# Kernel optimization log

Measured on AMD Instinct MI355X. Metric: run time of the kernel, lower is better.

Reference implementation:

```python
import math, functools
import numpy as np
import jax
import jax.numpy as jnp
from jax import lax

D_MODEL = 1024
BATCH = 2
SEQ = 8192
DEPTH = 2
DEC_BATCH = 128
DEC_SEQ = 4
PAST_LEN = 2048
PAGE_SIZE = 128

MIX_WIDTH = D_MODEL // 2
N_BRANCH = 3
NSA_HEADS = 8
NSA_HD = MIX_WIDTH // NSA_HEADS
NSA_KV = 2
NSA_GRP = NSA_HEADS // NSA_KV
CMP_LEN = 32
CMP_STRIDE = 16
CMP_HIDDEN = 64
SEL_LEN = 64
SEL_TOPK = 16
WINDOW = 512
Q_BLOCK = 128
FORCE_BONUS = 1000.0
GDN_HEADS = 4
GDN_HD = MIX_WIDTH // GDN_HEADS
CONV_W = 4
GDN_CHUNK = 64
RET_HEADS = 4
RET_HD = MIX_WIDTH // RET_HEADS
RET_CHUNK = 128
ROPE_BASE = 10000.0
D_FF = 4 * D_MODEL
PLE_DIM = 256
EPS = 1e-6
NEG = -1e30
IN_SIZES = (NSA_HEADS * NSA_HD, 6 * NSA_KV * NSA_HD, 3 * NSA_HEADS,
            3 * MIX_WIDTH, GDN_HEADS, GDN_HEADS, MIX_WIDTH,
            3 * MIX_WIDTH, MIX_WIDTH, N_BRANCH * D_MODEL)
IN_COLS = sum(IN_SIZES)


def rmsnorm(x, g):
    xf = x.astype(jnp.float32)
    y = xf * lax.rsqrt(jnp.mean(xf * xf, axis=-1, keepdims=True) + EPS)
    return (y * g.astype(jnp.float32)).astype(x.dtype)


def l2norm(x):
    return x * lax.rsqrt(jnp.sum(x * x, axis=-1, keepdims=True) + EPS)


def masked_softmax(s, mask):
    s = jnp.where(mask, s.astype(jnp.float32), NEG)
    return jax.nn.softmax(s, axis=-1) * jnp.any(mask, axis=-1, keepdims=True)


def to_chunks(x, c):
    b, t = x.shape[:2]
    x = x.reshape(b, t // c, c, *x.shape[2:])
    return jnp.swapaxes(jnp.moveaxis(x, 1, 0), 2, 3)


def from_chunks(x):
    x = jnp.moveaxis(jnp.swapaxes(x, 2, 3), 0, 1)
    return x.reshape(x.shape[0], -1, *x.shape[3:])


def rotary(x, pos):
    half = x.shape[-1] // 2
    inv = ROPE_BASE ** (-jnp.linspace(0.0, 1.0, half, dtype=jnp.float32))
    ang = pos.astype(jnp.float32)[:, None] * inv[None, :]
    cos = jnp.cos(ang)[None, :, None, :]
    sin = jnp.sin(ang)[None, :, None, :]
    xf = x.astype(jnp.float32)
    x1, x2 = xf[..., :half], xf[..., half:]
    return jnp.concatenate([x1 * cos - x2 * sin, x2 * cos + x1 * sin], axis=-1)


def compress(k, pe, w1, w2):
    b, t = k.shape[:2]
    nsub = t // CMP_STRIDE
    sub = k[:, :nsub * CMP_STRIDE].reshape(b, nsub, CMP_STRIDE, NSA_KV, NSA_HD)
    blocks = jnp.concatenate([sub[:, :-1], sub[:, 1:]], axis=2) + pe[:, None, :]
    flat = jnp.swapaxes(blocks, 2, 3).reshape(b, nsub - 1, NSA_KV, CMP_LEN * NSA_HD)
    return jax.nn.gelu(flat @ w1) @ w2


def nsa_core(q, q_pos, kc, vc, ks, vs, kw, vw, kw_pos, g):
    bsz, tq = q.shape[:2]
    scale = NSA_HD ** -0.5
    qg = q.reshape(bsz, tq, NSA_KV, NSA_GRP, NSA_HD)
    nc, ns = kc.shape[1], ks.shape[1]
    c_start = jnp.arange(nc) * CMP_STRIDE
    m_c = (c_start[None, :] + CMP_LEN - 1) <= q_pos[:, None]
    p_c = masked_softmax(jnp.einsum('btgjd,bngd->btgjn', qg, kc) * scale, m_c[None, :, None, None, :])
    o_c = jnp.einsum('btgjn,bngd->btgjd', p_c.astype(vc.dtype), vc)
    blk = jnp.arange(ns)
    overlap = ((c_start[:, None] < (blk[None, :] + 1) * SEL_LEN)
               & (blk[None, :] * SEL_LEN < c_start[:, None] + CMP_LEN)).astype(jnp.float32)
    imp = jnp.einsum('btgn,ns->btgs', jnp.sum(p_c, axis=3), overlap)
    valid = blk[None, :] * SEL_LEN <= q_pos[:, None]
    cur = q_pos[:, None] // SEL_LEN
    forced = (blk[None, :] == 0) | (blk[None, :] == cur) | (blk[None, :] == cur - 1)
    score = jnp.where(valid[None, :, None, :], imp + jnp.where(forced, FORCE_BONUS, 0.0)[None, :, None, :], NEG)
    _, idx = lax.top_k(score, min(SEL_TOPK, ns))
    sel_ok = jnp.take_along_axis(jnp.broadcast_to(valid[None, :, None, :], score.shape), idx, axis=-1)
    bi = jnp.arange(bsz)[:, None, None, None]
    gi = jnp.arange(NSA_KV)[None, None, :, None]
    kb = ks[bi, idx, :, gi, :]
    vb = vs[bi, idx, :, gi, :]
    kpos = idx[..., None] * SEL_LEN + jnp.arange(SEL_LEN)
    m_s = sel_ok[..., None] & (kpos <= q_pos[None, :, None, None, None])
    s_s = jnp.einsum('btgjd,btgkld->btgjkl', qg, kb) * scale
    p_s = masked_softmax(s_s.reshape(bsz, tq, NSA_KV, NSA_GRP, -1), m_s.reshape(bsz, tq, NSA_KV, 1, -1))
    o_s = jnp.einsum('btgjkl,btgkld->btgjd', p_s.reshape(s_s.shape).astype(vb.dtype), vb)
    m_w = ((kw_pos[None, :] <= q_pos[:, None]) & (kw_pos[None, :] > q_pos[:, None] - WINDOW)
           & (kw_pos[None, :] >= 0))
    p_w = masked_softmax(jnp.einsum('btgjd,bwgd->btgjw', qg, kw) * scale, m_w[None, :, None, None, :])
    o_w = jnp.einsum('btgjw,bwgd->btgjd', p_w.astype(vw.dtype), vw)
    gg = g.reshape(bsz, tq, NSA_KV, NSA_GRP, 3)
    o = gg[..., 0:1] * o_c + gg[..., 1:2] * o_s + gg[..., 2:3] * o_w
    return o.reshape(bsz, tq, NSA_HEADS * NSA_HD)


def nsa_prompt(q, kv, kvw, g, cmp_pe, cmp_w1, cmp_w2):
    bsz, t = q.shape[:2]
    kc = compress(kv[:, :, 0], cmp_pe[0], cmp_w1[0], cmp_w2[0])
    vc = compress(kv[:, :, 1], cmp_pe[1], cmp_w1[1], cmp_w2[1])
    ks = kv[:, :, 2].reshape(bsz, t // SEL_LEN, SEL_LEN, NSA_KV, NSA_HD)
    vs = kv[:, :, 3].reshape(bsz, t // SEL_LEN, SEL_LEN, NSA_KV, NSA_HD)
    win_pad = jnp.pad(kvw, ((0, 0), (WINDOW, 0), (0, 0), (0, 0), (0, 0)))
    span = WINDOW + Q_BLOCK

    def one_block(blk):
        s0 = blk * Q_BLOCK
        qb = lax.dynamic_slice_in_dim(q, s0, Q_BLOCK, axis=1)
        gb = lax.dynamic_slice_in_dim(g, s0, Q_BLOCK, axis=1)
        wb = lax.dynamic_slice_in_dim(win_pad, s0, span, axis=1)
        q_pos = s0 + jnp.arange(Q_BLOCK)
        kw_pos = s0 - WINDOW + jnp.arange(span)
        return nsa_core(qb, q_pos, kc, vc, ks, vs, wb[:, :, 0], wb[:, :, 1], kw_pos, gb)

    out = lax.map(one_block, jnp.arange(t // Q_BLOCK))
    out = jnp.moveaxis(out, 0, 1).reshape(bsz, t, NSA_HEADS * NSA_HD)
    return out, kv, kvw[:, t - min(WINDOW, t):]


def nsa_sample(q, kv, kvw, g, cache_kv, page_table, cache_win, cmp_pe, cmp_w1, cmp_w2):
    bsz, t = q.shape[:2]
    past = cache_kv[page_table].reshape(bsz, -1, 4, NSA_KV, NSA_HD).astype(kv.dtype)
    full = jnp.concatenate([past, kv], axis=1)
    tk = full.shape[1]
    kc = compress(full[:, :, 0], cmp_pe[0], cmp_w1[0], cmp_w2[0])
    vc = compress(full[:, :, 1], cmp_pe[1], cmp_w1[1], cmp_w2[1])
    ns = -(-tk // SEL_LEN)
    sel = jnp.pad(full[:, :, 2:4], ((0, 0), (0, ns * SEL_LEN - tk), (0, 0), (0, 0), (0, 0)))
    sel = sel.reshape(bsz, ns, SEL_LEN, 2, NSA_KV, NSA_HD)
    win = jnp.concatenate([cache_win.astype(kvw.dtype), kvw], axis=1)
    wk = cache_win.shape[1]
    kw_pos = PAST_LEN - wk + jnp.arange(wk + t)
    q_pos = PAST_LEN + jnp.arange(t)
    out = nsa_core(q, q_pos, kc, vc, sel[:, :, :, 0], sel[:, :, :, 1], win[:, :, 0], win[:, :, 1], kw_pos, g)
    return out, kv, win[:, win.shape[1] - min(WINDOW, tk):]


def causal_conv(x, prev, w):
    t = x.shape[1]
    xp = jnp.concatenate([prev.astype(x.dtype), x], axis=1)
    y = sum(xp[:, j:j + t] * w[j] for j in range(CONV_W))
    return y, xp[:, t:]


def gated_delta(q, k, v, beta, g, s0):
    c = GDN_CHUNK if q.shape[1] % GDN_CHUNK == 0 else q.shape[1]
    incl = jnp.tril(jnp.ones((c, c), bool))
    strict = jnp.tril(jnp.ones((c, c), bool), -1)
    eye = jnp.eye(c, dtype=jnp.float32)

    def step(s, inp):
        qc, kc, vc, bc, gc = inp
        gcum = jnp.cumsum(gc, axis=-1)
        diff = gcum[..., :, None] - gcum[..., None, :]
        decay = jnp.where(incl, jnp.exp(jnp.where(incl, diff, 0.0)), 0.0)
        a = jnp.where(strict, jnp.einsum('bhik,bhjk->bhij', kc, kc) * decay * bc[..., :, None], 0.0)
        rhs = jnp.concatenate([vc * bc[..., None], kc * (bc * jnp.exp(gcum))[..., None]], axis=-1)
        sol = lax.linalg.triangular_solve(eye + a, rhs, left_side=True, lower=True, unit_diagonal=True)
        u, w = sol[..., :GDN_HD], sol[..., GDN_HD:]
        v_new = u - jnp.einsum('bhik,bhkv->bhiv', w, s)
        qk = jnp.einsum('bhik,bhjk->bhij', qc, kc) * decay
        o = (jnp.einsum('bhik,bhkv->bhiv', qc * jnp.exp(gcum)[..., None], s)
             + jnp.einsum('bhij,bhjv->bhiv', qk, v_new))
        glast = gcum[..., -1:]
        s = s * jnp.exp(glast)[..., None] + jnp.einsum('bhjk,bhjv->bhkv', kc * jnp.exp(glast - gcum)[..., None], v_new)
        return s, o

    s, o = lax.scan(step, s0, tuple(to_chunks(a_, c) for a_ in (q, k, v, beta, g)))
    return from_chunks(o), s


def gdn_branch(qkv, a_in, b_in, z, conv_prev, s0, conv_w, a_log, dt_bias, norm_g):
    bsz, t, _ = qkv.shape
    y, conv_state = causal_conv(qkv, conv_prev, conv_w)
    y = jax.nn.silu(y).astype(jnp.float32)
    q, k, v = jnp.split(y, 3, axis=-1)
    shp = (bsz, t, GDN_HEADS, GDN_HD)
    q = l2norm(q.reshape(shp)) * (GDN_HD ** -0.5)
    k = l2norm(k.reshape(shp))
    v = v.reshape(shp)
    beta = jax.nn.sigmoid(b_in.astype(jnp.float32))
    g = -jnp.exp(a_log.astype(jnp.float32)) * jax.nn.softplus(a_in.astype(jnp.float32) + dt_bias.astype(jnp.float32))
    o, s = gated_delta(q, k, v, beta, g, s0.astype(jnp.float32))
    o = rmsnorm(o, norm_g) * jax.nn.silu(z.astype(jnp.float32).reshape(shp))
    return o.reshape(bsz, t, MIX_WIDTH).astype(qkv.dtype), conv_state, s


def retention(qkv, gate, pos, s0):
# ... rest of the reference not shown
```

## Files before the change

kernel.hip:

```cpp
#include <hip/hip_runtime.h>
#include <cstdio>
#include <cstdint>
namespace pg8 {
#define PG8_LAS __attribute__((address_space(3)))
typedef unsigned short bf16_t;
typedef short bf16x8 __attribute__((ext_vector_type(8)));
typedef float f32x4 __attribute__((ext_vector_type(4)));
typedef unsigned u32x4 __attribute__((ext_vector_type(4)));
constexpr int BM = 256, BK = 64, HALF = 128, HTB = HALF * BK * 2  , STAGE_BYTES = 8 * HTB, NXCD = 8, WGM = 8;

__host__ __device__ __forceinline__ int lds_byte(int r, int c) { const int st = (r >> 4) * 2 + (c >> 5), rr = r & 15, cc = c & 31, ob = rr * 64 + cc * 2; return st * 1024 + (ob ^ (((ob >> 9) & 1) << 5)); }
__host__ __device__ __forceinline__ void stage_rc(int b, int& R, int& C) { const int st = b / 1024, sb = b % 1024, swz = sb ^ (((sb >> 9) & 1) << 5); R = (st >> 1) * 16 + swz / 64; C = (st & 1) * 32 + (swz % 64) / 2; }
__host__ __device__ __forceinline__ int perm32(int rho) { const int n = rho >> 4, i = rho & 15; return 8 * (i >> 2) + 4 * n + (i & 3); }

struct Unit { int pm, pn; };
struct Gemm { const bf16_t* A; const bf16_t* Bt; int M, N, K; int lda, ldb; int a_shift, a_off; };

struct StaticOrder {
    int nM, nN, nwg, G, c;
    __host__ __device__ void init(int M, int N, int G_, int c_) { nM = M / BM; nN = N / BM; nwg = nM * nN; G = G_; c = c_; }
    __host__ __device__ bool next(int i, Unit& u) const {
        const long L = (long)i * G + c; if (L >= nwg) return false;
        int wgid = (int)L; { const int q = nwg / NXCD, r = nwg % NXCD, xcd = wgid % NXCD, off = wgid / NXCD; wgid = (xcd < r ? xcd * (q + 1) : r * (q + 1) + (xcd - r) * q) + off; }
        const int nig = WGM * nN, gid = wgid / nig, fm = gid * WGM, gsz = (nM - fm) < WGM ? (nM - fm) : WGM;
// ... 115 lines not shown
#undef PG8_SA
#undef PG8_SB
#undef PG8_STAGE
#undef PG8_LDA
#undef PG8_LDB
#undef PG8_MMA
#undef PG8_WAIT_V
#undef PG8_WAIT_L
#undef PG8_BAR
#undef PG8_SCHED
}
}
#define DI __device__ __forceinline__
#define GAS __attribute__((address_space(1)))
#define LAS __attribute__((address_space(3)))
typedef unsigned short bf16;
typedef unsigned v4u __attribute__((ext_vector_type(4)));
typedef unsigned v2u __attribute__((ext_vector_type(2)));
typedef float f32x4 __attribute__((ext_vector_type(4)));
typedef float f32x2 __attribute__((ext_vector_type(2)));
typedef short bf16x8 __attribute__((ext_vector_type(8)));
typedef short s16x4 __attribute__((ext_vector_type(4)));
typedef GAS unsigned gu32;

constexpr int DM = 1024, TP = 8192, MP = 16384, MS = 512, MROWS = 16896, LDZ = 8704, DFF = 4096, PLE = 256, NLAYER = 2;
constexpr int ZC_Q = 0, ZC_KC = 512, ZC_VC = 640, ZC_KS = 768, ZC_VS = 896, ZC_KW = 1024, ZC_VW = 1152, ZC_GQKV = 1280, ZC_GZ = 2816, ZC_RQKV = 3328, ZC_RG = 4864, ZC_MG = 5376, ZC_SM = 8448;
constexpr float EPS = 1e-6f;
constexpr size_t O_YP = 0, O_YS = O_YP + (size_t)MP * DM, O_KVP = O_YS + (size_t)MS * DM, O_KVS = O_KVP + (size_t)2 * MP * 512, O_WINP = O_KVS + (size_t)2 * MS * 512,
                 O_WINS = O_WINP + (size_t)2 * 2 * 512 * 256, O_CVP = O_WINS + (size_t)2 * 128 * 512 * 256, O_CVS = O_CVP + (size_t)2 * 2 * 3 * 1536, O_GSP = O_CVS + (size_t)2 * 128 * 3 * 1536,
                 O_GSS = O_GSP + (size_t)2 * 2 * 4 * 16384, O_RSP = O_GSS + (size_t)2 * 128 * 4 * 16384, O_RSS = O_RSP + (size_t)2 * 2 * 4 * 16384, O_END = O_RSS + (size_t)2 * 128 * 4 * 16384;

DI float bf2f(unsigned short b) { return __uint_as_float((unsigned)b << 16); }
DI unsigned f2bf(float f) { unsigned u = __float_as_uint(f); return (u + 0x7fffu + ((u >> 16) & 1u)) >> 16; }
DI unsigned pk2(float lo, float hi) { return f2bf(lo) | (f2bf(hi) << 16); }
DI float lo_bf(unsigned w) { return __uint_as_float(w << 16); }
DI float hi_bf(unsigned w) { return __uint_as_float(w & 0xffff0000u); }
DI float sigmoidf_(float x) { return 1.f / (1.f + __expf(-x)); }
DI float siluf_(float x) { return x / (1.f + __expf(-x)); }
DI v4u pack8(const f32x4 a, const f32x4 b) { v4u w; w.x = pk2(a[0], a[1]); w.y = pk2(a[2], a[3]); w.z = pk2(b[0], b[1]); w.w = pk2(b[2], b[3]); return w; }
DI void unpack8(const v4u w, f32x4& a, f32x4& b) { a[0] = lo_bf(w.x); a[1] = hi_bf(w.x); a[2] = lo_bf(w.y); a[3] = hi_bf(w.y); b[0] = lo_bf(w.z); b[1] = hi_bf(w.z); b[2] = lo_bf(w.w); b[3] = hi_bf(w.w); }

template <int M> DI int shxi(int v, int lane) {
    if constexpr (M < 32) return __builtin_amdgcn_ds_swizzle(v, (M << 10) | 0x1f);
    else return __builtin_amdgcn_ds_bpermute((lane ^ 32) << 2, v);
}
template <int M> DI float shx(float v, int lane) { return __int_as_float(shxi<M>(__float_as_int(v), lane)); }
DI float wave_sum(float v, int lane) { v += shx<1>(v, lane); v += shx<2>(v, lane); v += shx<4>(v, lane); v += shx<8>(v, lane); v += shx<16>(v, lane); v += shx<32>(v, lane); return v; }

namespace epi {
using pg8::Unit; using pg8::bf16_t;
DI float row_rstd(const float* SS, int row, int fq, int lane) {
    const f32x4 p = *(const f32x4*)(SS + (size_t)row * 16 + 4 * fq);
    float s = (p[0] + p[1]) + (p[2] + p[3]); s += shx<16>(s, lane); s += shx<32>(s, lane);
    return rsqrtf(s * (1.f / DM) + EPS);
}
struct EpiA {
    static constexpr bool PERM = true, AFTER_DRAIN = false;
    bf16* Z; float* ZS; const float* SS; float* out; int layer;
    DI void operator()(const f32x4 (&acc)[2][2][4][2], const Unit& u, int wr, int wc, int fr, int fq) const {
        asm volatile("" : "+v"(fr), "+v"(fq), "+s"(wr), "+s"(wc));
        const int pn = u.pn;
#pragma unroll
        for (int ai = 0; ai < 2; ++ai)
#pragma unroll
            for (int m = 0; m < 4; ++m) {
                const int row = u.pm * 256 + ai * 128 + wr * 64 + m * 16 + fr;
                const float rstd = row_rstd(SS, row, fq, fr + 16 * fq);
// ... 806 lines not shown
#pragma unroll
    for (int kt = 0; kt < 4; ++kt)
#pragma unroll
        for (int i = 0; i < 4; ++i) { const float p = ok(16 * kt + 4 * quad + i) ? exp2f((s[kt][i] - mn) * SM_C) : 0.f; s[kt][i] = p; ls += p; }
    ls += shx<16>(ls, lane); ls += shx<32>(ls, lane);
    st.l = st.l * alpha + ls; st.m = mn;
#pragma unroll
    for (int dt = 0; dt < 4; ++dt) st.O[dt] *= alpha;
#pragma unroll
    for (int ii = 0; ii < 2; ++ii) {
        const bf16x8 pb = pack_frag(s[2 * ii], s[2 * ii + 1]);
#pragma unroll
        for (int dt = 0; dt < 4; ++dt) {
            const LAS unsigned char* vp = VT + (16 * dt + rl) * 144 + (32 * ii + 4 * quad) * 2;
            st.O[dt] = mfma16(mk_frag(*(const LAS v2u*)vp, *(const LAS v2u*)(vp + 32)), pb, st.O[dt]);
        }
    }
}
DI void attn_accum(f32x4 (&Of)[4], const AttnState& st, float gate) {
    const float sc = st.l > 0.f ? gate / st.l : 0.f;
#pragma unroll
    for (int dt = 0; dt < 4; ++dt) Of[dt] += st.O[dt] * sc;
}
DI void vt_write(LAS unsigned char* VT, int d0, int key, const v4u w) {
    LAS unsigned char* d = VT + d0 * 144 + key * 2;
    *(LAS bf16*)(d) = (bf16)(w.x & 0xffff); *(LAS bf16*)(d + 144) = (bf16)(w.x >> 16); *(LAS bf16*)(d + 2 * 144) = (bf16)(w.y & 0xffff); *(LAS bf16*)(d + 3 * 144) = (bf16)(w.y >> 16);
    *(LAS bf16*)(d + 4 * 144) = (bf16)(w.z & 0xffff); *(LAS bf16*)(d + 5 * 144) = (bf16)(w.z >> 16); *(LAS bf16*)(d + 6 * 144) = (bf16)(w.w & 0xffff); *(LAS bf16*)(d + 7 * 144) = (bf16)(w.w >> 16);
}
DI void stage_wg(LAS unsigned char* Kt, LAS unsigned char* VT, const bf16* kb, const bf16* vb, size_t stride, int tid, bool do_v) {
    const int key = tid >> 3, ch = tid & 7;
    *(LAS v4u*)(Kt + key * 144 + ch * 16) = *(const v4u*)(kb + key * stride + ch * 8);
    if (do_v) vt_write(VT, ch * 8, key, *(const v4u*)(vb + key * stride + ch * 8));
}
DI int top16(float v0, float v1, int lane) {
    int sel = 0;
#pragma unroll 1
    for (int r = 0; r < 16; ++r) {
        float bv; int bi;
        if (v0 >= v1) { bv = v0; bi = lane; } else { bv = v1; bi = lane + 64; }
#define T16_STEP(M) { const float ov = shx<M>(bv, lane); const int oi = shxi<M>(bi, lane); const bool take = (ov > bv) || (ov == bv && oi < bi); bv = take ? ov : bv; bi = take ? oi : bi; }
        T16_STEP(32) T16_STEP(16) T16_STEP(8) T16_STEP(4) T16_STEP(2) T16_STEP(1)
#undef T16_STEP
        const bool h0 = (bi == lane), h1 = (bi == lane + 64);
        v0 = h0 ? -3e38f : v0; v1 = h1 ? -3e38f : v1; sel |= (h0 ? 1 : 0) | (h1 ? 2 : 0);
    }
    return sel;
}

typedef short v4i16_t __attribute__((ext_vector_type(4)));
DI s16x4 vtr(const LAS unsigned char* p) { return __builtin_bit_cast(s16x4, __builtin_amdgcn_ds_read_tr16_b64_v4i16((LAS v4i16_t*)p)); }
DI bf16x8 cat4(s16x4 a, s16x4 b) { bf16x8 r; r[0] = a[0]; r[1] = a[1]; r[2] = a[2]; r[3] = a[3]; r[4] = b[0]; r[5] = b[1]; r[6] = b[2]; r[7] = b[3]; return r; }
DI void attn_step3(const LAS unsigned char* Kt, const LAS unsigned char* Vt, const bf16x8 (&qf)[2], AttnState& st, int lo, int hi, bool active, int rl, int quad) {
    active = active && (hi >= lo);
    if (!__any(active)) return;
    f32x4 s[4]; qk_tile(Kt, qf, s, rl, quad);
    const int lane = rl + 16 * quad;
    const bool full = __all((lo <= 0 && hi >= 63) || !active);
    const int kq = 4 * quad - lo; const unsigned rng = (unsigned)(hi - lo);
    float lm;
    if (full) {
        const float a0 = fmaxf(fmaxf(s[0][0], s[0][1]), fmaxf(s[0][2], s[0][3])), a1 = fmaxf(fmaxf(s[1][0], s[1][1]), fmaxf(s[1][2], s[1][3]));
        const float a2 = fmaxf(fmaxf(s[2][0], s[2][1]), fmaxf(s[2][2], s[2][3])), a3 = fmaxf(fmaxf(s[3][0], s[3][1]), fmaxf(s[3][2], s[3][3]));
        lm = fmaxf(fmaxf(a0, a1), fmaxf(a2, a3));
    } else {
        lm = -3e38f;
#pragma unroll
// ... 11 lines not shown
        for (int dt = 0; dt < 4; ++dt) st.O[dt] *= alpha;
    }
    const float mc = active ? st.m * SM_C : __builtin_inff();
    float ls = 0.f;
    if (full) {
#pragma unroll
        for (int kt = 0; kt < 4; ++kt)
#pragma unroll
            for (int i = 0; i < 4; ++i) { const float p = __builtin_amdgcn_exp2f(s[kt][i] * SM_C - mc); s[kt][i] = p; ls += p; }
    } else {
#pragma unroll
        for (int kt = 0; kt < 4; ++kt)
#pragma unroll
            for (int i = 0; i < 4; ++i) { const float p = ((unsigned)(kq + 16 * kt + i) <= rng) ? __builtin_amdgcn_exp2f(s[kt][i] * SM_C - mc) : 0.f; s[kt][i] = p; ls += p; }
    }
    st.l += ls;
#pragma unroll
    for (int ii = 0; ii < 2; ++ii) {
        const bf16x8 pb = pack_frag(s[2 * ii], s[2 * ii + 1]);
#pragma unroll
        for (int dt = 0; dt < 4; ++dt) {
            const LAS unsigned char* vp = Vt + (32 * ii + 4 * quad + (rl >> 2)) * 144 + (16 * dt + 4 * (rl & 3)) * 2;
            st.O[dt] = mfma16(cat4(vtr(vp), vtr(vp + 16 * 144)), pb, st.O[dt]);
        }
    }
}
DI float attn_rowsum(const AttnState& st, int lane) { float l = st.l; l += shx<16>(l, lane); l += shx<32>(l, lane); return l; }
DI void attn_accum3(f32x4 (&Of)[4], const AttnState& st, float gate, int lane) {
    const float l = attn_rowsum(st, lane);
    const float sc = l > 0.f ? gate / l : 0.f;
#pragma unroll
    for (int dt = 0; dt < 4; ++dt) Of[dt] += st.O[dt] * sc;
}
DI void nsa_prompt_unit(Frame& F, int layer, int unit) {
    int lane = F.lane, wave = F.wave; asm volatile("" : "+v"(lane), "+s"(wave));
    const int tid = wave * 64 + lane, quad = lane >> 4, rl = lane & 15;
    const int b = unit >> 9, g = (unit >> 8) & 1, tt = unit & 255, t0 = 32 * tt;
    unsigned char* ws = KWS();
    const bf16* Z = (const bf16*)(ws + WS_Z);
    const float* ZS = (const float*)(ws + WS_ZS);
    LAS unsigned char* TB = F.lds;
    LAS float* AIMP = (LAS float*)(F.lds + 36864);
    LAS unsigned* SEL = (LAS unsigned*)(F.lds + 102400);
    const int tk = 4 * wave + (rl >> 2), t = t0 + tk, head = 4 * g + (rl & 3);
    const size_t row = (size_t)b * TP + t;
    bf16x8 qf[2];
    qf[0] = ld_frag_g(Z + row * LDZ + ZC_Q + head * 64 + quad * 8); qf[1] = ld_frag_g(Z + row * LDZ + ZC_Q + head * 64 + 32 + quad * 8);
    const float gc = sigmoidf_(ZS[row * 32 + head * 3]), gs = sigmoidf_(ZS[row * 32 + head * 3 + 1]), gw = sigmoidf_(ZS[row * 32 + head * 3 + 2]);
    f32x4 Of[4];
#pragma unroll
    for (int i = 0; i < 4; ++i) Of[i] = (f32x4){0.f, 0.f, 0.f, 0.f};
    AttnState st;
    const int nct = (t0 >> 10) + 1;
    const bf16* KC = (const bf16*)(ws + WS_KC) + ((size_t)(0 * 2 + b) * 512 * 2 + g) * 64;
    const bf16* VC = (const bf16*)(ws + WS_KC) + ((size_t)(1 * 2 + b) * 512 * 2 + g) * 64;
    const bf16* Zb = Z + (size_t)b * TP * LDZ + g * 64;
    const int skey = tid >> 3, sch = tid & 7;
    const int wlo = (t0 - 511 > 0 ? t0 - 511 : 0) >> 6, nwin = ((t0 + 31) >> 6) - wlo + 1;
    v4u rk0, rv0, rk1, rv1, rk2, rv2;
    const int n1 = nwin + 2 * nct;
#define SEG1_ISSUE(i, rk, rv) do { const int i_ = (i); if (i_ < nwin) { const bf16* p_ = Zb + (size_t)(64 * (wlo + i_) + skey) * LDZ + sch * 8; rk = *(const v4u*)(p_ + ZC_KW); rv = *(const v4u*)(p_ + ZC_VW); } \
        else { const int jt_ = (i_ - nwin) % nct; const size_t o_ = (size_t)(64 * jt_ + skey) * 128 + sch * 8; rk = *(const v4u*)(KC + o_); rv = *(const v4u*)(VC + o_); } } while (0)
#define COMMIT(bufi, rk, rv) do { LAS unsigned char* d_ = TB + (bufi) * 18432 + skey * 144 + sch * 16; *(LAS v4u*)d_ = rk; *(LAS v4u*)(d_ + 9216) = rv; } while (0)
    attn_reset(st);
    float mfin = 0.f, il = 0.f;
#define SEG1_COMPUTE(i) do { \
        const LAS unsigned char* Kt = TB + ((i) & 1) * 18432; const LAS unsigned char* Vt = Kt + 9216; \
        if ((i) < nwin) { \
            const int kb = 64 * (wlo + (i)); \
            attn_step3(Kt, Vt, qf, st, t - 511 - kb, t - kb, true, rl, quad); \
            if ((i) == nwin - 1) { attn_accum3(Of, st, gw, lane); attn_reset(st); } \
        } else if ((i) < nwin + nct) { \
            const int nb = 64 * ((i) - nwin); \
            attn_step3(Kt, Vt, qf, st, 0, ((t - 31) >> 4) - nb, true, rl, quad); \
            if ((i) == nwin + nct - 1) { attn_accum3(Of, st, gc, lane); mfin = st.m * SM_C; const float lt_ = attn_rowsum(st, lane); il = lt_ > 0.f ? 1.f / lt_ : 0.f; } \
        } else { \
            const int jt = (i) - nwin - nct; \
            f32x4 s[4]; qk_tile(Kt, qf, s, rl, quad); \
            _Pragma("unroll") for (int kt = 0; kt < 4; ++kt) \
            _Pragma("unroll") for (int e = 0; e < 4; ++e) { \
                    const int n = 64 * jt + 16 * kt + 4 * quad + e; \
                    float p = (16 * n + 31 <= t) ? __builtin_amdgcn_exp2f(s[kt][e] * SM_C - mfin) * il : 0.f; \
                    p += shx<1>(p, lane); p += shx<2>(p, lane); \
                    if ((rl & 3) == 0) AIMP[tk * 512 + n] = p; \
                } \
        } } while (0)
#define SEG1_STEP(i, rkc, rvc, rkn, rvn) do { if ((i) < n1) { SEG1_COMPUTE(i); if ((i) + 1 < n1) COMMIT(((i) + 1) & 1, rkn, rvn); __syncthreads(); if ((i) + 3 < n1) SEG1_ISSUE((i) + 3, rkc, rvc); } } while (0)
    SEG1_ISSUE(0, rk0, rv0); if (n1 > 1) SEG1_ISSUE(1, rk1, rv1); if (n1 > 2) SEG1_ISSUE(2, rk2, rv2);
    COMMIT(0, rk0, rv0); __syncthreads();
    for (int i = 0; i < n1; i += 3) { SEG1_STEP(i, rk0, rv0, rk1, rv1); SEG1_STEP(i + 1, rk1, rv1, rk2, rv2); SEG1_STEP(i + 2, rk2, rv2, rk0, rv0); }
    {
        const int nav = nct * 64;
#pragma unroll 1
        for (int q = 0; q < 4; ++q) {
            const int tq = 4 * wave + q, tp = t0 + tq, cur = tp >> 6;
            float sc2[2];
#pragma unroll
            for (int e = 0; e < 2; ++e) {
                const int sblk = lane + 64 * e;
                float imp = 0.f;
#pragma unroll
                for (int d = -1; d <= 3; ++d) { const int n = 4 * sblk + d; if (n >= 0 && n < nav) imp += AIMP[tq * 512 + n]; }
                const bool valid = sblk <= cur, forced = (sblk == 0) || (sblk == cur) || (sblk == cur - 1);
                sc2[e] = valid ? imp + (forced ? 1000.f : 0.f) : -1e30f;
            }
            const int sel = top16(sc2[0], sc2[1], lane);
            const unsigned long long m0 = __ballot((sel & 1) && (lane <= cur)), m1 = __ballot((sel & 2) && (lane + 64 <= cur));
            if (lane == 0) { SEL[tq * 4 + 0] = (unsigned)m0; SEL[tq * 4 + 1] = (unsigned)(m0 >> 32); SEL[tq * 4 + 2] = (unsigned)m1; SEL[tq * 4 + 3] = (unsigned)(m1 >> 32); }
        }
    }
    __syncthreads();
    unsigned un[4], my[4], wv[4];
#pragma unroll
    for (int w = 0; w < 4; ++w) { unsigned v = (lane < 32) ? SEL[lane * 4 + w] : 0u;
        v |= (unsigned)shxi<1>((int)v, lane); v |= (unsigned)shxi<2>((int)v, lane); v |= (unsigned)shxi<4>((int)v, lane); v |= (unsigned)shxi<8>((int)v, lane); v |= (unsigned)shxi<16>((int)v, lane); v |= (unsigned)shxi<32>((int)v, lane);
        un[w] = __builtin_amdgcn_readfirstlane(v); my[w] = SEL[tk * 4 + w];
        wv[w] = SEL[(4 * wave) * 4 + w] | SEL[(4 * wave + 1) * 4 + w] | SEL[(4 * wave + 2) * 4 + w] | SEL[(4 * wave + 3) * 4 + w]; wv[w] = __builtin_amdgcn_readfirstlane(wv[w]); }
    attn_reset(st);
    {
        unsigned w0 = un[0], w1 = un[1], w2 = un[2], w3 = un[3];
#define NEXT_BLK(dst) do { if (w0) { dst = __builtin_ctz(w0); w0 &= w0 - 1u; } else if (w1) { dst = 32 + __builtin_ctz(w1); w1 &= w1 - 1u; } else if (w2) { dst = 64 + __builtin_ctz(w2); w2 &= w2 - 1u; } \
        else if (w3) { dst = 96 + __builtin_ctz(w3); w3 &= w3 - 1u; } else dst = -1; } while (0)
#define SEG2_ISSUE(blk_, rk, rv) do { const bf16* p_ = Zb + (size_t)(64 * (blk_) + skey) * LDZ + sch * 8; rk = *(const v4u*)(p_ + ZC_KS); rv = *(const v4u*)(p_ + ZC_VS); } while (0)
        int bq0, bq1, bq2, bq3;
        NEXT_BLK(bq0); NEXT_BLK(bq1); NEXT_BLK(bq2);
        SEG2_ISSUE(bq0, rk0, rv0); if (bq1 >= 0) SEG2_ISSUE(bq1, rk1, rv1); if (bq2 >= 0) SEG2_ISSUE(bq2, rk2, rv2);
        COMMIT(0, rk0, rv0); __syncthreads();
        int i = 0;
#define SEG2_STEP(rkc, rvc, rkn, rvn) do { if (bq0 >= 0) { \
            NEXT_BLK(bq3); \
            const LAS unsigned char* Kt = TB + (i & 1) * 18432; const LAS unsigned char* Vt = Kt + 9216; \
            const int wsel = bq0 >> 5, bit = bq0 & 31; \
            const unsigned wword = wsel == 0 ? wv[0] : wsel == 1 ? wv[1] : wsel == 2 ? wv[2] : wv[3]; \
            if ((wword >> bit) & 1u) { \
                const unsigned mword = wsel == 0 ? my[0] : wsel == 1 ? my[1] : wsel == 2 ? my[2] : my[3]; \
                const bool mine = (mword >> bit) & 1u; const int kb = 64 * bq0; \
                attn_step3(Kt, Vt, qf, st, 0, t - kb, mine, rl, quad); \
            } \
            if (bq1 >= 0) COMMIT((i + 1) & 1, rkn, rvn); \
            __syncthreads(); \
            if (bq3 >= 0) SEG2_ISSUE(bq3, rkc, rvc); \
            bq0 = bq1; bq1 = bq2; bq2 = bq3; ++i; } } while (0)
        while (bq0 >= 0) { SEG2_STEP(rk0, rv0, rk1, rv1); SEG2_STEP(rk1, rv1, rk2, rv2); SEG2_STEP(rk2, rv2, rk0, rv0); }
    }
    attn_accum3(Of, st, gs, lane);
#undef SEG1_ISSUE
#undef SEG1_COMPUTE
#undef SEG1_STEP
#undef SEG2_ISSUE
#undef SEG2_STEP
#undef COMMIT
#undef NEXT_BLK
    bf16* MIX = (bf16*)(ws + WS_MIX) + row * 1536 + head * 64;
#pragma unroll
    for (int dt = 0; dt < 4; ++dt) { v2u w; w.x = pk2(Of[dt][0], Of[dt][1]); w.y = pk2(Of[dt][2], Of[dt][3]); *(v2u*)(MIX + 16 * dt + 4 * quad) = w; }
    __syncthreads();
}

#define CB() asm volatile("" ::: "memory")
DI void stage_wave_f32(LAS unsigned char* Kt, LAS unsigned char* Vt, const float* kb, const float* vb, size_t stride, int lane) {
    const int k0 = lane >> 3, ch = lane & 7;
#pragma unroll
    for (int h = 0; h < 4; ++h) {
        const float* src = (h < 2 ? kb : vb); LAS unsigned char* dst = (h < 2 ? Kt : Vt); const int r0 = (h & 1) * 32;
        f32x4 a[4][2];
#pragma unroll
        for (int it = 0; it < 4; ++it) { const float* kp = src + (size_t)(r0 + it * 8 + k0) * stride + ch * 8; a[it][0] = *(const f32x4*)kp; a[it][1] = *(const f32x4*)(kp + 4); }
#pragma unroll
        for (int it = 0; it < 4; ++it) *(LAS v4u*)(dst + (r0 + it * 8 + k0) * 144 + ch * 16) = pack8(a[it][0], a[it][1]);
        asm volatile("" ::: "memory");
    }
}
DI void stage_wave_b16(LAS unsigned char* Kt, LAS unsigned char* Vt, const bf16* kb, const bf16* vb, size_t stride, int nvalid, int lane, bool do_v) {
    const int k0 = lane >> 3, ch = lane & 7;
    const v4u z = (v4u){0u, 0u, 0u, 0u};
#pragma unroll
    for (int it = 0; it < 8; ++it) {
        const int key = it * 8 + k0; const bool v = key < nvalid;
        *(LAS v4u*)(Kt + key * 144 + ch * 16) = v ? *(const v4u*)(kb + key * stride + ch * 8) : z;
        if (do_v) *(LAS v4u*)(Vt + key * 144 + ch * 16) = v ? *(const v4u*)(vb + key * stride + ch * 8) : z;
    }
}
DI void nsa_sample_unit(Frame& F, int layer, int s) {
// ... 12 lines not shown
    const float gc = sigmoidf_(ZS[row * 32 + head * 3]), gs = sigmoidf_(ZS[row * 32 + head * 3 + 1]), gw = sigmoidf_(ZS[row * 32 + head * 3 + 2]);
    f32x4 Of[4];
#pragma unroll
    for (int i = 0; i < 4; ++i) Of[i] = (f32x4){0.f, 0.f, 0.f, 0.f};
    AttnState st;
    const bf16* KC = (const bf16*)(ws + WS_KCS) + ((size_t)(0 * 128 + s) * 128 * 2 + g) * 64;
    const bf16* VC = (const bf16*)(ws + WS_KCS) + ((size_t)(1 * 128 + s) * 128 * 2 + g) * 64;
    attn_reset(st);
#pragma unroll 1
    for (int jt = 0; jt < 2; ++jt) {
        stage_wave_b16(Kt, Vt, KC + (size_t)64 * jt * 128, VC + (size_t)64 * jt * 128, 128, 64, lane, true); CB();
        attn_step3(Kt, Vt, qf, st, 0, 126 - 64 * jt, true, rl, quad); CB();
    }
    attn_accum3(Of, st, q4 == 0 ? gc : 0.f, lane);
    {
        const float mfin = st.m * SM_C, lt = attn_rowsum(st, lane), il = lt > 0.f ? 1.f / lt : 0.f;
#pragma unroll 1
        for (int jt = 0; jt < 2; ++jt) {
            stage_wave_b16(Kt, Vt, KC + (size_t)64 * jt * 128, VC, 128, 64, lane, false); CB();
            f32x4 sv[4]; qk_tile(Kt, qf, sv, rl, quad); CB();
#pragma unroll
            for (int kt = 0; kt < 4; ++kt)
#pragma unroll
                for (int i = 0; i < 4; ++i) {
                    const int n = 64 * jt + 16 * kt + 4 * quad + i;
                    float p = (n <= 126) ? __builtin_amdgcn_exp2f(sv[kt][i] * SM_C - mfin) * il : 0.f;
                    p += shx<1>(p, lane); p += shx<2>(p, lane);
                    if ((rl & 3) == 0) AIMP[j * 128 + n] = p;
                }
        }
    }
    CB();
    unsigned long long msk[4];
#pragma unroll 1
    for (int q = 0; q < 4; ++q) {
        float imp = 0.f;
#pragma unroll
        for (int d = -1; d <= 3; ++d) { const int n = 4 * lane + d; if (n >= 0 && n <= 126 && lane < 33) imp += AIMP[q * 128 + n]; }
        const bool forced = (lane == 0) || (lane == 32) || (lane == 31);
        const float sc = (lane < 33) ? imp + (forced ? 1000.f : 0.f) : -3e38f;
        const int sel = top16(sc, -3e38f, lane);
        msk[q] = __ballot((sel & 1) && lane < 33);
    }
    CB();
    const unsigned long long un = msk[0] | msk[1] | msk[2] | msk[3];
    const unsigned long long mym = j == 0 ? msk[0] : j == 1 ? msk[1] : j == 2 ? msk[2] : msk[3];
    const int* pt = (const int*)KIN(7);
    AttnState sw;
    attn_reset(st); attn_reset(sw);
    {
        unsigned long long word = un; int idx = 0;
        while (word) {
            const int blk = __builtin_ctzll(word); word &= word - 1ull;
            if ((idx++ & 3) != q4) continue;
            if (blk < 32) {
                const int phys = pt[s * 16 + (blk >> 1)];
                const float* base = KIN(2) + ((size_t)(layer * 2560 + phys) * 128 + (blk & 1) * 64) * 512 + g * 64;
                stage_wave_f32(Kt, Vt, base + 256, base + 384, 512, lane); CB();
            } else {
                stage_wave_b16(Kt, Vt, Z + (size_t)(MP + 4 * s) * LDZ + ZC_KS + g * 64, Z + (size_t)(MP + 4 * s) * LDZ + ZC_VS + g * 64, LDZ, 4, lane, true); CB();
            }
            attn_step3(Kt, Vt, qf, st, 0, qpos - 64 * blk, (mym >> blk) & 1ull, rl, quad); CB();
        }
#pragma unroll 1
        for (int jt = 0; jt < 9; ++jt) {
            if ((idx++ & 3) != q4) continue;
            if (jt < 8) { const float* base = KIN(3) + ((size_t)(layer * 128 + s) * 512 + 64 * jt) * 256 + g * 64; stage_wave_f32(Kt, Vt, base, base + 128, 256, lane); CB(); }
            else { stage_wave_b16(Kt, Vt, Z + (size_t)(MP + 4 * s) * LDZ + ZC_KW + g * 64, Z + (size_t)(MP + 4 * s) * LDZ + ZC_VW + g * 64, LDZ, 4, lane, true); CB(); }
            attn_step3(Kt, Vt, qf, sw, j + 1 - 64 * jt, 512 + j - 64 * jt, true, rl, quad); CB();
        }
    }
    int lane2 = lane; asm volatile("" : "+v"(lane2));
    LAS float* X = (LAS float*)(F.lds + wave * 18432);
    {
        const float ls = attn_rowsum(st, lane), lw = attn_rowsum(sw, lane);
// ... 337 lines not shown
```

Before: 4.988 ms.

## Pair NSA attention tiles with 4-slot staging and rank-based top-k selection

```diff
diff --git a/kernel.hip b/kernel.hip
--- a/kernel.hip
+++ b/kernel.hip
@@ -171,7 +171,8 @@
 
 DI float bf2f(unsigned short b) { return __uint_as_float((unsigned)b << 16); }
 DI unsigned f2bf(float f) { unsigned u = __float_as_uint(f); return (u + 0x7fffu + ((u >> 16) & 1u)) >> 16; }
-DI unsigned pk2(float lo, float hi) { return f2bf(lo) | (f2bf(hi) << 16); }
+typedef __bf16 bf16x2_t __attribute__((ext_vector_type(2)));
+DI unsigned pk2(float lo, float hi) { const f32x2 v = {lo, hi}; return __builtin_bit_cast(unsigned, __builtin_convertvector(v, bf16x2_t)); }
 DI float lo_bf(unsigned w) { return __uint_as_float(w << 16); }
 DI float hi_bf(unsigned w) { return __uint_as_float(w & 0xffff0000u); }
 DI float sigmoidf_(float x) { return 1.f / (1.f + __expf(-x)); }
@@ -1044,6 +1045,12 @@
     *(LAS v4u*)(Kt + key * 144 + ch * 16) = *(const v4u*)(kb + key * stride + ch * 8);
     if (do_v) vt_write(VT, ch * 8, key, *(const v4u*)(vb + key * stride + ch * 8));
 }
+DI unsigned score_key(float s, bool valid, int idx) { return valid ? (((__float_as_uint(s) | 0x80000000u) & ~127u) | (unsigned)(127 - idx)) : 0u; }
+DI int key_rank(const LAS unsigned* K, int ng4, unsigned k) {
+    int r = 0;
+    for (int g = 0; g < ng4; ++g) { const v4u v = *(const LAS v4u*)(K + 4 * g); r += (v.x > k) + (v.y > k) + (v.z > k) + (v.w > k); }
+    return r;
+}
 DI int top16(float v0, float v1, int lane) {
     int sel = 0;
 #pragma unroll 1
@@ -1121,6 +1128,76 @@
 #pragma unroll
     for (int dt = 0; dt < 4; ++dt) Of[dt] += st.O[dt] * sc;
 }
+DI float tile_max(const f32x4 (&s)[4], bool full, int kq, unsigned rng) {
+    float lm;
+    if (full) {
+        const float a0 = fmaxf(fmaxf(s[0][0], s[0][1]), fmaxf(s[0][2], s[0][3])), a1 = fmaxf(fmaxf(s[1][0], s[1][1]), fmaxf(s[1][2], s[1][3]));
+        const float a2 = fmaxf(fmaxf(s[2][0], s[2][1]), fmaxf(s[2][2], s[2][3])), a3 = fmaxf(fmaxf(s[3][0], s[3][1]), fmaxf(s[3][2], s[3][3]));
+        lm = fmaxf(fmaxf(a0, a1), fmaxf(a2, a3));
+    } else {
+        lm = -3e38f;
+#pragma unroll
+        for (int kt = 0; kt < 4; ++kt)
+#pragma unroll
+            for (int i = 0; i < 4; ++i) lm = ((unsigned)(kq + 16 * kt + i) <= rng) ? fmaxf(lm, s[kt][i]) : lm;
+    }
+    return lm;
+}
+DI float tile_exp(f32x4 (&s)[4], bool full, int kq, unsigned rng, float mc) {
+    float ls = 0.f;
+    if (full) {
+#pragma unroll
+        for (int kt = 0; kt < 4; ++kt)
+#pragma unroll
+            for (int i = 0; i < 4; ++i) { const float p = __builtin_amdgcn_exp2f(s[kt][i] * SM_C - mc); s[kt][i] = p; ls += p; }
+    } else {
+#pragma unroll
+        for (int kt = 0; kt < 4; ++kt)
+#pragma unroll
+            for (int i = 0; i < 4; ++i) { const float p = ((unsigned)(kq + 16 * kt + i) <= rng) ? __builtin_amdgcn_exp2f(s[kt][i] * SM_C - mc) : 0.f; s[kt][i] = p; ls += p; }
+    }
+    return ls;
+}
+DI void tile_pv(const LAS unsigned char* Vt, const f32x4 (&s)[4], f32x4 (&O)[4], int rl, int quad) {
+#pragma unroll
+    for (int ii = 0; ii < 2; ++ii) {
+        const bf16x8 pb = pack_frag(s[2 * ii], s[2 * ii + 1]);
+#pragma unroll
+        for (int dt = 0; dt < 4; ++dt) {
+            const LAS unsigned char* vp = Vt + (32 * ii + 4 * quad + (rl >> 2)) * 144 + (16 * dt + 4 * (rl & 3)) * 2;
+            O[dt] = mfma16(cat4(vtr(vp), vtr(vp + 16 * 144)), pb, O[dt]);
+        }
+    }
+}
+DI void attn_step_pair(const LAS unsigned char* K0, const LAS unsigned char* V0, int lo0, int hi0, bool act0,
+                       const LAS unsigned char* K1, const LAS unsigned char* V1, int lo1, int hi1, bool act1,
+                       const bf16x8 (&qf)[2], AttnState& st, int rl, int quad) {
+    act0 = act0 && (hi0 >= lo0); act1 = act1 && (hi1 >= lo1);
+    const bool any0 = __any(act0), any1 = __any(act1);
+    if (!any0 && !any1) return;
+    const int lane = rl + 16 * quad;
+    f32x4 s0[4], s1[4];
+    if (any0) qk_tile(K0, qf, s0, rl, quad);
+    if (any1) qk_tile(K1, qf, s1, rl, quad);
+    const bool full0 = __all((lo0 <= 0 && hi0 >= 63) || !act0), full1 = __all((lo1 <= 0 && hi1 >= 63) || !act1);
+    const int kq0 = 4 * quad - lo0, kq1 = 4 * quad - lo1; const unsigned rng0 = (unsigned)(hi0 - lo0), rng1 = (unsigned)(hi1 - lo1);
+    float lm = -3e38f;
+    if (any0) { const float a = tile_max(s0, full0, kq0, rng0); lm = act0 ? a : lm; }
+    if (any1) { const float a = tile_max(s1, full1, kq1, rng1); lm = act1 ? fmaxf(lm, a) : lm; }
+    if (__any(lm > st.m + 320.f)) {
+        float mx = fmaxf(lm, shx<16>(lm, lane)); mx = fmaxf(mx, shx<32>(mx, lane));
+        const float mn = fmaxf(st.m, mx);
+        const float alpha = __builtin_amdgcn_exp2f((st.m - mn) * SM_C);
+        st.l *= alpha; st.m = mn;
+#pragma unroll
+        for (int dt = 0; dt < 4; ++dt) st.O[dt] *= alpha;
+    }
+    const float mcb = st.m * SM_C;
+    if (any0) st.l += tile_exp(s0, full0, kq0, rng0, act0 ? mcb : __builtin_inff());
+    if (any1) st.l += tile_exp(s1, full1, kq1, rng1, act1 ? mcb : __builtin_inff());
+    if (any0) tile_pv(V0, s0, st.O, rl, quad);
+    if (any1) tile_pv(V1, s1, st.O, rl, quad);
+}
 DI void nsa_prompt_unit(Frame& F, int layer, int unit) {
     int lane = F.lane, wave = F.wave; asm volatile("" : "+v"(lane), "+s"(wave));
     const int tid = wave * 64 + lane, quad = lane >> 4, rl = lane & 15;
@@ -1129,8 +1206,8 @@
     const bf16* Z = (const bf16*)(ws + WS_Z);
     const float* ZS = (const float*)(ws + WS_ZS);
     LAS unsigned char* TB = F.lds;
-    LAS float* AIMP = (LAS float*)(F.lds + 36864);
-    LAS unsigned* SEL = (LAS unsigned*)(F.lds + 102400);
+    LAS float* AIMP = (LAS float*)(F.lds + 73728);
+    LAS unsigned* SEL = (LAS unsigned*)(F.lds + 139264);
     const int tk = 4 * wave + (rl >> 2), t = t0 + tk, head = 4 * g + (rl & 3);
     const size_t row = (size_t)b * TP + t;
     bf16x8 qf[2];
@@ -1146,44 +1223,57 @@
     const bf16* Zb = Z + (size_t)b * TP * LDZ + g * 64;
     const int skey = tid >> 3, sch = tid & 7;
     const int wlo = (t0 - 511 > 0 ? t0 - 511 : 0) >> 6, nwin = ((t0 + 31) >> 6) - wlo + 1;
-    v4u rk0, rv0, rk1, rv1, rk2, rv2;
-    const int n1 = nwin + 2 * nct;
-#define SEG1_ISSUE(i, rk, rv) do { const int i_ = (i); if (i_ < nwin) { const bf16* p_ = Zb + (size_t)(64 * (wlo + i_) + skey) * LDZ + sch * 8; rk = *(const v4u*)(p_ + ZC_KW); rv = *(const v4u*)(p_ + ZC_VW); } \
-        else { const int jt_ = (i_ - nwin) % nct; const size_t o_ = (size_t)(64 * jt_ + skey) * 128 + sch * 8; rk = *(const v4u*)(KC + o_); rv = *(const v4u*)(VC + o_); } } while (0)
-#define COMMIT(bufi, rk, rv) do { LAS unsigned char* d_ = TB + (bufi) * 18432 + skey * 144 + sch * 16; *(LAS v4u*)d_ = rk; *(LAS v4u*)(d_ + 9216) = rv; } while (0)
+    const int nwe = (nwin + 1) & ~1, nce = (nct + 1) & ~1;
+    v4u rkA, rvA, rkB, rvB;
+#define COMMIT(slot, rk, rv) do { LAS unsigned char* d_ = TB + (slot) * 18432 + skey * 144 + sch * 16; *(LAS v4u*)d_ = rk; *(LAS v4u*)(d_ + 9216) = rv; } while (0)
+    const int n1 = nwe + 2 * nce;
+#define SEG1_VALID(i) ((i) < nwe ? (i) < nwin : (((i) - nwe) < nce ? ((i) - nwe) < nct : ((i) - nwe - nce) < nct))
+#define SEG1_ISSUE(i, rk, rv) do { const int i_ = (i); if (i_ < n1 && SEG1_VALID(i_)) { if (i_ < nwe) { const bf16* p_ = Zb + (size_t)(64 * (wlo + i_) + skey) * LDZ + sch * 8; rk = *(const v4u*)(p_ + ZC_KW); rv = *(const v4u*)(p_ + ZC_VW); } \
+        else { const int jt_ = (i_ - nwe) % nce; const size_t o_ = (size_t)(64 * jt_ + skey) * 128 + sch * 8; rk = *(const v4u*)(KC + o_); rv = *(const v4u*)(VC + o_); } } } while (0)
     attn_reset(st);
     float mfin = 0.f, il = 0.f;
-#define SEG1_COMPUTE(i) do { \
-        const LAS unsigned char* Kt = TB + ((i) & 1) * 18432; const LAS unsigned char* Vt = Kt + 9216; \
-        if ((i) < nwin) { \
-            const int kb = 64 * (wlo + (i)); \
-            attn_step3(Kt, Vt, qf, st, t - 511 - kb, t - kb, true, rl, quad); \
-            if ((i) == nwin - 1) { attn_accum3(Of, st, gw, lane); attn_reset(st); } \
-        } else if ((i) < nwin + nct) { \
-            const int nb = 64 * ((i) - nwin); \
-            attn_step3(Kt, Vt, qf, st, 0, ((t - 31) >> 4) - nb, true, rl, quad); \
-            if ((i) == nwin + nct - 1) { attn_accum3(Of, st, gc, lane); mfin = st.m * SM_C; const float lt_ = attn_rowsum(st, lane); il = lt_ > 0.f ? 1.f / lt_ : 0.f; } \
-        } else { \
-            const int jt = (i) - nwin - nct; \
-            f32x4 s[4]; qk_tile(Kt, qf, s, rl, quad); \
-            _Pragma("unroll") for (int kt = 0; kt < 4; ++kt) \
-            _Pragma("unroll") for (int e = 0; e < 4; ++e) { \
-                    const int n = 64 * jt + 16 * kt + 4 * quad + e; \
-                    float p = (16 * n + 31 <= t) ? __builtin_amdgcn_exp2f(s[kt][e] * SM_C - mfin) * il : 0.f; \
-                    p += shx<1>(p, lane); p += shx<2>(p, lane); \
-                    if ((rl & 3) == 0) AIMP[tk * 512 + n] = p; \
-                } \
-        } } while (0)
-#define SEG1_STEP(i, rkc, rvc, rkn, rvn) do { if ((i) < n1) { SEG1_COMPUTE(i); if ((i) + 1 < n1) COMMIT(((i) + 1) & 1, rkn, rvn); __syncthreads(); if ((i) + 3 < n1) SEG1_ISSUE((i) + 3, rkc, rvc); } } while (0)
-    SEG1_ISSUE(0, rk0, rv0); if (n1 > 1) SEG1_ISSUE(1, rk1, rv1); if (n1 > 2) SEG1_ISSUE(2, rk2, rv2);
-    COMMIT(0, rk0, rv0); __syncthreads();
-    for (int i = 0; i < n1; i += 3) { SEG1_STEP(i, rk0, rv0, rk1, rv1); SEG1_STEP(i + 1, rk1, rv1, rk2, rv2); SEG1_STEP(i + 2, rk2, rv2, rk0, rv0); }
+    SEG1_ISSUE(0, rkA, rvA); SEG1_ISSUE(1, rkB, rvB);
+    COMMIT(0, rkA, rvA); COMMIT(1, rkB, rvB);
+    SEG1_ISSUE(2, rkA, rvA); SEG1_ISSUE(3, rkB, rvB);
+    __syncthreads();
+    for (int i = 0; i < n1; i += 2) {
+        const LAS unsigned char* K0 = TB + (i & 3) * 18432; const LAS unsigned char* K1 = TB + ((i + 1) & 3) * 18432;
+        if (i < nwe) {
+            const int kb0 = 64 * (wlo + i), kb1 = kb0 + 64;
+            attn_step_pair(K0, K0 + 9216, t - 511 - kb0, t - kb0, true, K1, K1 + 9216, t - 511 - kb1, t - kb1, (i + 1) < nwin, qf, st, rl, quad);
+            if (i + 2 == nwe) { attn_accum3(Of, st, gw, lane); attn_reset(st); }
+        } else if (i < nwe + nce) {
+            const int nb0 = 64 * (i - nwe), nb1 = nb0 + 64;
+            attn_step_pair(K0, K0 + 9216, 0, ((t - 31) >> 4) - nb0, true, K1, K1 + 9216, 0, ((t - 31) >> 4) - nb1, (i + 1 - nwe) < nct, qf, st, rl, quad);
+            if (i + 2 == nwe + nce) { attn_accum3(Of, st, gc, lane); mfin = st.m * SM_C; const float lt_ = attn_rowsum(st, lane); il = lt_ > 0.f ? 1.f / lt_ : 0.f; }
+        } else {
+#pragma unroll
+            for (int e2 = 0; e2 < 2; ++e2) {
+                const int jt = i + e2 - nwe - nce;
+                if (jt < nct) {
+                    f32x4 s[4]; qk_tile(e2 ? K1 : K0, qf, s, rl, quad);
+#pragma unroll
+                    for (int kt = 0; kt < 4; ++kt)
+#pragma unroll
+                        for (int e = 0; e < 4; ++e) {
+                            const int n = 64 * jt + 16 * kt + 4 * quad + e;
+                            float p = (16 * n + 31 <= t) ? __builtin_amdgcn_exp2f(s[kt][e] * SM_C - mfin) * il : 0.f;
+                            p += shx<1>(p, lane); p += shx<2>(p, lane);
+                            if ((rl & 3) == 0) AIMP[tk * 512 + n] = p;
+                        }
+                }
+            }
+        }
+        if (i + 2 < n1) { if (SEG1_VALID(i + 2)) COMMIT((i + 2) & 3, rkA, rvA); if (SEG1_VALID(i + 3)) COMMIT((i + 3) & 3, rkB, rvB); }
+        __syncthreads();
+        SEG1_ISSUE(i + 4, rkA, rvA); SEG1_ISSUE(i + 5, rkB, rvB);
+    }
     {
         const int nav = nct * 64;
-#pragma unroll 1
+        LAS unsigned* KS = (LAS unsigned*)(TB + wave * 2048);
+#pragma unroll
         for (int q = 0; q < 4; ++q) {
-            const int tq = 4 * wave + q, tp = t0 + tq, cur = tp >> 6;
-            float sc2[2];
+            const int tq = 4 * wave + q, cur = (t0 + tq) >> 6;
 #pragma unroll
             for (int e = 0; e < 2; ++e) {
                 const int sblk = lane + 64 * e;
@@ -1191,10 +1281,16 @@
 #pragma unroll
                 for (int d = -1; d <= 3; ++d) { const int n = 4 * sblk + d; if (n >= 0 && n < nav) imp += AIMP[tq * 512 + n]; }
                 const bool valid = sblk <= cur, forced = (sblk == 0) || (sblk == cur) || (sblk == cur - 1);
-                sc2[e] = valid ? imp + (forced ? 1000.f : 0.f) : -1e30f;
-            }
-            const int sel = top16(sc2[0], sc2[1], lane);
-            const unsigned long long m0 = __ballot((sel & 1) && (lane <= cur)), m1 = __ballot((sel & 2) && (lane + 64 <= cur));
+                KS[q * 128 + sblk] = score_key(imp + (forced ? 1000.f : 0.f), valid, sblk);
+            }
+        }
+        asm volatile("" ::: "memory");
+#pragma unroll
+        for (int q = 0; q < 4; ++q) {
+            const int tq = 4 * wave + q, cur = (t0 + tq) >> 6, ng4 = (cur >> 2) + 1;
+            const unsigned k0 = KS[q * 128 + lane], k1 = KS[q * 128 + 64 + lane];
+            const bool s0 = (lane <= cur) && key_rank(KS + q * 128, ng4, k0) < 16, s1 = (lane + 64 <= cur) && key_rank(KS + q * 128, ng4, k1) < 16;
+            const unsigned long long m0 = __ballot(s0), m1 = __ballot(s1);
             if (lane == 0) { SEL[tq * 4 + 0] = (unsigned)m0; SEL[tq * 4 + 1] = (unsigned)(m0 >> 32); SEL[tq * 4 + 2] = (unsigned)m1; SEL[tq * 4 + 3] = (unsigned)(m1 >> 32); }
         }
     }
@@ -1210,34 +1306,33 @@
         unsigned w0 = un[0], w1 = un[1], w2 = un[2], w3 = un[3];
 #define NEXT_BLK(dst) do { if (w0) { dst = __builtin_ctz(w0); w0 &= w0 - 1u; } else if (w1) { dst = 32 + __builtin_ctz(w1); w1 &= w1 - 1u; } else if (w2) { dst = 64 + __builtin_ctz(w2); w2 &= w2 - 1u; } \
         else if (w3) { dst = 96 + __builtin_ctz(w3); w3 &= w3 - 1u; } else dst = -1; } while (0)
-#define SEG2_ISSUE(blk_, rk, rv) do { const bf16* p_ = Zb + (size_t)(64 * (blk_) + skey) * LDZ + sch * 8; rk = *(const v4u*)(p_ + ZC_KS); rv = *(const v4u*)(p_ + ZC_VS); } while (0)
-        int bq0, bq1, bq2, bq3;
-        NEXT_BLK(bq0); NEXT_BLK(bq1); NEXT_BLK(bq2);
-        SEG2_ISSUE(bq0, rk0, rv0); if (bq1 >= 0) SEG2_ISSUE(bq1, rk1, rv1); if (bq2 >= 0) SEG2_ISSUE(bq2, rk2, rv2);
-        COMMIT(0, rk0, rv0); __syncthreads();
+#define SEG2_ISSUE(blk_, rk, rv) do { if ((blk_) >= 0) { const bf16* p_ = Zb + (size_t)(64 * (blk_) + skey) * LDZ + sch * 8; rk = *(const v4u*)(p_ + ZC_KS); rv = *(const v4u*)(p_ + ZC_VS); } } while (0)
+#define BLK_WORD(arr, blk_) (((blk_) >> 5) == 0 ? arr[0] : ((blk_) >> 5) == 1 ? arr[1] : ((blk_) >> 5) == 2 ? arr[2] : arr[3])
+        int c0, c1, n0, n1b, m0, m1;
+        NEXT_BLK(c0); NEXT_BLK(c1); NEXT_BLK(n0); NEXT_BLK(n1b);
+        SEG2_ISSUE(c0, rkA, rvA); SEG2_ISSUE(c1, rkB, rvB);
+        COMMIT(0, rkA, rvA); if (c1 >= 0) COMMIT(1, rkB, rvB);
+        SEG2_ISSUE(n0, rkA, rvA); SEG2_ISSUE(n1b, rkB, rvB);
+        __syncthreads();
         int i = 0;
-#define SEG2_STEP(rkc, rvc, rkn, rvn) do { if (bq0 >= 0) { \
-            NEXT_BLK(bq3); \
-            const LAS unsigned char* Kt = TB + (i & 1) * 18432; const LAS unsigned char* Vt = Kt + 9216; \
-            const int wsel = bq0 >> 5, bit = bq0 & 31; \
-            const unsigned wword = wsel == 0 ? wv[0] : wsel == 1 ? wv[1] : wsel == 2 ? wv[2] : wv[3]; \
-            if ((wword >> bit) & 1u) { \
-                const unsigned mword = wsel == 0 ? my[0] : wsel == 1 ? my[1] : wsel == 2 ? my[2] : my[3]; \
-                const bool mine = (mword >> bit) & 1u; const int kb = 64 * bq0; \
-                attn_step3(Kt, Vt, qf, st, 0, t - kb, mine, rl, quad); \
-            } \
-            if (bq1 >= 0) COMMIT((i + 1) & 1, rkn, rvn); \
-            __syncthreads(); \
-            if (bq3 >= 0) SEG2_ISSUE(bq3, rkc, rvc); \
-            bq0 = bq1; bq1 = bq2; bq2 = bq3; ++i; } } while (0)
-        while (bq0 >= 0) { SEG2_STEP(rk0, rv0, rk1, rv1); SEG2_STEP(rk1, rv1, rk2, rv2); SEG2_STEP(rk2, rv2, rk0, rv0); }
+        while (c0 >= 0) {
+            NEXT_BLK(m0); NEXT_BLK(m1);
+            const LAS unsigned char* K0 = TB + (i & 3) * 18432; const LAS unsigned char* K1 = TB + ((i + 1) & 3) * 18432;
+            const int cc1 = c1 >= 0 ? c1 : 0;
+            const bool need0 = (BLK_WORD(wv, c0) >> (c0 & 31)) & 1u, need1 = (c1 >= 0) && ((BLK_WORD(wv, cc1) >> (cc1 & 31)) & 1u);
+            const bool mine0 = need0 && ((BLK_WORD(my, c0) >> (c0 & 31)) & 1u), mine1 = need1 && ((BLK_WORD(my, cc1) >> (cc1 & 31)) & 1u);
+            attn_step_pair(K0, K0 + 9216, 0, t - 64 * c0, mine0, K1, K1 + 9216, 0, t - 64 * cc1, mine1, qf, st, rl, quad);
+            if (n0 >= 0) COMMIT((i + 2) & 3, rkA, rvA); if (n1b >= 0) COMMIT((i + 3) & 3, rkB, rvB);
+            __syncthreads();
+            SEG2_ISSUE(m0, rkA, rvA); SEG2_ISSUE(m1, rkB, rvB);
+            c0 = n0; c1 = n1b; n0 = m0; n1b = m1; i += 2;
+        }
     }
     attn_accum3(Of, st, gs, lane);
 #undef SEG1_ISSUE
-#undef SEG1_COMPUTE
-#undef SEG1_STEP
+#undef SEG1_VALID
 #undef SEG2_ISSUE
-#undef SEG2_STEP
+#undef BLK_WORD
 #undef COMMIT
 #undef NEXT_BLK
     bf16* MIX = (bf16*)(ws + WS_MIX) + row * 1536 + head * 64;
@@ -1316,15 +1411,23 @@
     }
     CB();
     unsigned long long msk[4];
-#pragma unroll 1
-    for (int q = 0; q < 4; ++q) {
-        float imp = 0.f;
-#pragma unroll
-        for (int d = -1; d <= 3; ++d) { const int n = 4 * lane + d; if (n >= 0 && n <= 126 && lane < 33) imp += AIMP[q * 128 + n]; }
-        const bool forced = (lane == 0) || (lane == 32) || (lane == 31);
-        const float sc = (lane < 33) ? imp + (forced ? 1000.f : 0.f) : -3e38f;
-        const int sel = top16(sc, -3e38f, lane);
-        msk[q] = __ballot((sel & 1) && lane < 33);
+    {
+        unsigned keys[4];
+#pragma unroll
+        for (int q = 0; q < 4; ++q) {
+            float imp = 0.f;
+#pragma unroll
+            for (int d = -1; d <= 3; ++d) { const int n = 4 * lane + d; if (n >= 0 && n <= 126 && lane < 33) imp += AIMP[q * 128 + n]; }
+            const bool forced = (lane == 0) || (lane == 32) || (lane == 31);
+            keys[q] = score_key(imp + (forced ? 1000.f : 0.f), lane < 33, lane);
+        }
+        CB();
+        LAS unsigned* KS = (LAS unsigned*)Kt;
+#pragma unroll
+        for (int q = 0; q < 4; ++q) KS[q * 64 + lane] = keys[q];
+        CB();
+#pragma unroll
+        for (int q = 0; q < 4; ++q) msk[q] = __ballot(lane < 33 && key_rank(KS + q * 64, 9, keys[q]) < 16);
     }
     CB();
     const unsigned long long un = msk[0] | msk[1] | msk[2] | msk[3];
```

Result: faster. 4.743 ms (-4.9%).
